# Kernel optimization log

Measured on AMD Instinct MI355X. Metric: run time of the kernel, lower is better.

The kernel has to match this reference:

```python
"""Two-layer hybrid streaming encoder trunk, one inference step for two request groups.

Layer i uses token mixer (i mod 2): even layers = multi-scale causal pooling mixer
(PoolFormer style, windows 2/4/8/16 over four channel groups), odd layers = forgetting
attention (FoX, per-frame causal, no positional encoding). Each layer is a Conformer-style
macaron: half-step SwiGLU FFN -> token mixer -> half-step SwiGLU FFN, each sub-layer
post-normalised with DeepNorm: x <- LayerNorm(alpha * x + r * f(x)), alpha = (2*DEPTH)^(1/4),
r = 1/2 for the FFNs and 1 for the mixer.

Inputs:
  x_prompt       (BATCH, SEQ, D_MODEL)            first SEQ frames of new streams (positions 0..SEQ-1)
  x_sample       (DEC_BATCH, DEC_SEQ, D_MODEL)    next frames of running streams (positions PAST_LEN..)
  state_pool     (N_POOL_LAYERS, DEC_BATCH, POOL_STATE, D_MODEL)  last 15 pooling-mixer input rows
  cache_fox_k    (N_FOX_LAYERS, DEC_BATCH, PAST_LEN, FOX_HEADS, FOX_HEAD_DIM)
  cache_fox_v    (N_FOX_LAYERS, DEC_BATCH, PAST_LEN, FOX_HEADS, FOX_HEAD_DIM)
  cache_fox_logf (N_FOX_LAYERS, DEC_BATCH, PAST_LEN, FOX_HEADS)   per-row log forget gate
  weights: ln_g/ln_b (DEPTH,3,D), ffn_w1/ffn_w3 (DEPTH,2,D,D_FF), ffn_w2 (DEPTH,2,D_FF,D),
           pool_w (N_POOL_LAYERS,4,G,G), pool_scale (N_POOL_LAYERS,D),
           fox_w_in (N_FOX_LAYERS,D,3D+H), fox_b_f (N_FOX_LAYERS,H), fox_w_o (N_FOX_LAYERS,D,D)

Returns the tuple
  (y_prompt       (BATCH, SEQ, D_MODEL),
   y_sample       (DEC_BATCH, DEC_SEQ, D_MODEL),
   pool_prompt    (N_POOL_LAYERS, BATCH, POOL_STATE, D_MODEL)      final pooling buffer of prompt streams,
   pool_sample    (N_POOL_LAYERS, DEC_BATCH, POOL_STATE, D_MODEL)  updated pooling buffer of running streams,
   k_prompt       (N_FOX_LAYERS, BATCH, SEQ, FOX_HEADS, FOX_HEAD_DIM),
   v_prompt       (N_FOX_LAYERS, BATCH, SEQ, FOX_HEADS, FOX_HEAD_DIM),
   logf_prompt    (N_FOX_LAYERS, BATCH, SEQ, FOX_HEADS),
   k_sample       (N_FOX_LAYERS, DEC_BATCH, DEC_SEQ, FOX_HEADS, FOX_HEAD_DIM),
   v_sample       (N_FOX_LAYERS, DEC_BATCH, DEC_SEQ, FOX_HEADS, FOX_HEAD_DIM),
   logf_sample    (N_FOX_LAYERS, DEC_BATCH, DEC_SEQ, FOX_HEADS))

All mixers are per-frame causal, hence also chunk-causal for CHUNK = 64.
"""
import jax, jax.numpy as jnp
from jax import lax

D_MODEL = 2048
BATCH = 1
SEQ = 16384
DEPTH = 2
DEC_BATCH = 32
DEC_SEQ = 16
PAST_LEN = 2048

N_MIXERS = 2
N_POOL_LAYERS = (DEPTH + 1) // 2
N_FOX_LAYERS = DEPTH // 2
POOL_WINDOWS = (2, 4, 8, 16)
N_POOL_GROUPS = len(POOL_WINDOWS)
POOL_GROUP = D_MODEL // N_POOL_GROUPS
POOL_STATE = max(POOL_WINDOWS) - 1
FOX_HEAD_DIM = 128
FOX_HEADS = D_MODEL // FOX_HEAD_DIM
D_FF = 4 * D_MODEL
Q_BLOCK = 128
LN_EPS = 1e-5
DN_ALPHA = (2 * DEPTH) ** 0.25
DN_BETA = (8 * DEPTH) ** -0.25
FORGET_BIAS_INIT = 3.0


def layer_norm(x, g, b):
    xf = x.astype(jnp.float32)
    mu = jnp.mean(xf, axis=-1, keepdims=True)
    var = jnp.mean(jnp.square(xf - mu), axis=-1, keepdims=True)
    return ((xf - mu) * lax.rsqrt(var + LN_EPS) * g + b).astype(x.dtype)


def swiglu(x, w1, w3, w2):
    return (jax.nn.silu(x @ w1) * (x @ w3)) @ w2


def pool_mix(x, prev, start_pos, w_grp, scale):
    """Causal multi-scale pooling. x (B,T,D), prev (B,POOL_STATE,D) = preceding input rows.
    Group g: mean over trailing window POOL_WINDOWS[g] (valid frames only) minus the frame,
    then per-group linear map and per-channel scale."""
    B, T, D = x.shape
    xr = jnp.concatenate([prev, x], axis=1)
    xe = xr.astype(jnp.float32)
    cs = jnp.concatenate([jnp.zeros_like(xe[:, :1]), jnp.cumsum(xe, axis=1)], axis=1)
    end = cs[:, POOL_STATE + 1:]
    pos = start_pos + jnp.arange(T)
    diffs = []
    for g, w in enumerate(POOL_WINDOWS):
        sl = slice(g * POOL_GROUP, (g + 1) * POOL_GROUP)
        win = end[:, :, sl] - cs[:, POOL_STATE + 1 - w:POOL_STATE + 1 - w + T, sl]
        cnt = jnp.minimum(pos + 1, w).astype(jnp.float32)[None, :, None]
        diffs.append(win / cnt - xe[:, POOL_STATE:, sl])
    d = jnp.stack(diffs, axis=2).astype(x.dtype)
    y = jnp.einsum('btgc,gcd->btgd', d, w_grp).reshape(B, T, D)
    return y * scale, xr[:, -POOL_STATE:]


def fox_project(x, w_in, b_f):
    """Single combined q/k/v/forget projection. Returns q,k,v (B,T,H,DH), logf (B,T,H) f32."""
    B, T, D = x.shape
    p = x @ w_in
    q, k, v, fl = jnp.split(p, [D, 2 * D, 3 * D], axis=-1)
    shp = (B, T, FOX_HEADS, FOX_HEAD_DIM)
    logf = jax.nn.log_sigmoid(fl.astype(jnp.float32) + b_f.astype(jnp.float32))
    return q.reshape(shp), k.reshape(shp), v.reshape(shp), logf


def fox_attend_prompt(q, k, v, logf):
    """Forgetting attention over the whole prompt, swept in 128-query blocks.
    logit[t,s] = q_t.k_s / sqrt(dh) + C[t] - C[s], C = cumsum(log f), s <= t."""
    B, S, H, DH = q.shape
    scale = DH ** -0.5
    c = jnp.cumsum(logf, axis=1)
    cT = c.transpose(0, 2, 1)
    nb = S // Q_BLOCK
    qb = q.reshape(B, nb, Q_BLOCK, H, DH).transpose(1, 0, 2, 3, 4)
    cb = cT.reshape(B, H, nb, Q_BLOCK).transpose(2, 0, 1, 3)
    kpos = jnp.arange(S)

    def block(args):
        i, qi, ci = args
        s = jnp.einsum('bqhd,bkhd->bhqk', qi, k, preferred_element_type=jnp.float32) * scale
        s = s + ci[..., None] - cT[:, :, None, :]
        qpos = i * Q_BLOCK + jnp.arange(Q_BLOCK)
        s = jnp.where(kpos[None, :] <= qpos[:, None], s, -jnp.inf)
        p = jax.nn.softmax(s, axis=-1)
        return jnp.einsum('bhqk,bkhd->bqhd', p.astype(v.dtype), v)

    o = lax.map(block, (jnp.arange(nb), qb, cb))
    return o.transpose(1, 0, 2, 3, 4).reshape(B, S, H * DH)


def fox_attend_sample(q, k_new, v_new, logf_new, k_cache, v_cache, logf_cache):
    """New frames attend to cached rows (positions 0..P-1) and to themselves causally."""
    B, T, H, DH = q.shape
    P = k_cache.shape[1]
    scale = DH ** -0.5
    k = jnp.concatenate([k_cache.astype(k_new.dtype), k_new], axis=1)
    v = jnp.concatenate([v_cache.astype(v_new.dtype), v_new], axis=1)
    lf = jnp.concatenate([logf_cache.astype(jnp.float32), logf_new], axis=1)
    cT = jnp.cumsum(lf, axis=1).transpose(0, 2, 1)
    s = jnp.einsum('bqhd,bkhd->bhqk', q, k, preferred_element_type=jnp.float32) * scale
    s = s + cT[:, :, P:, None] - cT[:, :, None, :]
    qpos = P + jnp.arange(T)
    kpos = jnp.arange(P + T)
    s = jnp.where(kpos[None, :] <= qpos[:, None], s, -jnp.inf)
    p = jax.nn.softmax(s, axis=-1)
    o = jnp.einsum('bhqk,bkhd->bqhd', p.astype(v.dtype), v)
    return o.reshape(B, T, H * DH)


def run_trunk(x, start_pos, pool_prev, fox_cache, ln_g, ln_b, ffn_w1, ffn_w3, ffn_w2,
              pool_w, pool_scale, fox_w_in, fox_b_f, fox_w_o):
    """pool_prev / fox_cache are None for first chunks (no history)."""
    B = x.shape[0]
    pool_new, k_new, v_new, lf_new = [], [], [], []
    for i in range(DEPTH):
        j = i // N_MIXERS
        h = swiglu(x, ffn_w1[i, 0], ffn_w3[i, 0], ffn_w2[i, 0])
        x = layer_norm(DN_ALPHA * x + 0.5 * h, ln_g[i, 0], ln_b[i, 0])
        if i % N_MIXERS == 0:
            prev = jnp.zeros((B, POOL_STATE, D_MODEL), x.dtype) if pool_prev is None else pool_prev[j].astype(x.dtype)
            m, st = pool_mix(x, prev, start_pos, pool_w[j], pool_scale[j])
            pool_new.append(st)
        else:
            q, k, v, lf = fox_project(x, fox_w_in[j], fox_b_f[j])
            if fox_cache is None:
                o = fox_attend_prompt(q, k, v, lf)
            else:
                ck, cv, cl = fox_cache
                o = fox_attend_sample(q, k, v, lf, ck[j], cv[j], cl[j])
            m = o @ fox_w_o[j]
            k_new.append(k)
            v_new.append(v)
            lf_new.append(lf)
        x = layer_norm(DN_ALPHA * x + m, ln_g[i, 1], ln_b[i, 1])
        h = swiglu(x, ffn_w1[i, 1], ffn_w3[i, 1], ffn_w2[i, 1])
        x = layer_norm(DN_ALPHA * x + 0.5 * h, ln_g[i, 2], ln_b[i, 2])
    return x, jnp.stack(pool_new), jnp.stack(k_new), jnp.stack(v_new), jnp.stack(lf_new)


def setup_inputs(seed: int = 0) -> dict:
    key = jax.random.key(seed)
    ks = jax.random.split(key, 20)
    f32 = jnp.float32

    def nrm(k, shape, s):
        return jax.random.normal(k, shape, f32) * s

    D, H = D_MODEL, FOX_HEADS
    x_prompt = nrm(ks[0], (BATCH, SEQ, D), 1.0)
    x_sample = nrm(ks[1], (DEC_BATCH, DEC_SEQ, D), 1.0)
    state_pool = nrm(ks[2], (N_POOL_LAYERS, DEC_BATCH, POOL_STATE, D), 1.0)
    cache_fox_k = nrm(ks[3], (N_FOX_LAYERS, DEC_BATCH, PAST_LEN, H, FOX_HEAD_DIM), 1.0)
    cache_fox_v = nrm(ks[4], (N_FOX_LAYERS, DEC_BATCH, PAST_LEN, H, FOX_HEAD_DIM), 1.0)
    cache_fox_logf = jax.nn.log_sigmoid(FORGET_BIAS_INIT + nrm(ks[5], (N_FOX_LAYERS, DEC_BATCH, PAST_LEN, H), 1.0))
    ln_g = 1.0 + nrm(ks[6], (DEPTH, 3, D), 0.02)
    ln_b = nrm(ks[7], (DEPTH, 3, D), 0.02)
    ffn_w1 = nrm(ks[8], (DEPTH, 2, D, D_FF), D ** -0.5)
    ffn_w3 = nrm(ks[9], (DEPTH, 2, D, D_FF), D ** -0.5)
    ffn_w2 = nrm(ks[10], (DEPTH, 2, D_FF, D), D_FF ** -0.5 * DN_BETA)
    pool_w = nrm(ks[11], (N_POOL_LAYERS, N_POOL_GROUPS, POOL_GROUP, POOL_GROUP), POOL_GROUP ** -0.5 * DN_BETA)
    pool_scale = 1.0 + nrm(ks[12], (N_POOL_LAYERS, D), 0.02)
    w_qk = nrm(ks[13], (N_FOX_LAYERS, D, 2 * D), D ** -0.5)
    w_v = nrm(ks[14], (N_FOX_LAYERS, D, D), D ** -0.5 * DN_BETA)
    w_f = nrm(ks[15], (N_FOX_LAYERS, D, H), D ** -0.5)
    fox_w_in = jnp.concatenate([w_qk, w_v, w_f], axis=-1)
    fox_b_f = FORGET_BIAS_INIT + nrm(ks[16], (N_FOX_LAYERS, H), 0.1)
    fox_w_o = nrm(ks[17], (N_FOX_LAYERS, D, D), D ** -0.5 * DN_BETA)
    return {"x_prompt": x_prompt, "x_sample": x_sample, "state_pool": state_pool,
            "cache_fox_k": cache_fox_k, "cache_fox_v": cache_fox_v, "cache_fox_logf": cache_fox_logf,
            "ln_g": ln_g, "ln_b": ln_b, "ffn_w1": ffn_w1, "ffn_w3": ffn_w3, "ffn_w2": ffn_w2,
            "pool_w": pool_w, "pool_scale": pool_scale, "fox_w_in": fox_w_in, "fox_b_f": fox_b_f,
            "fox_w_o": fox_w_o}


def reference(x_prompt, x_sample, state_pool, cache_fox_k, cache_fox_v, cache_fox_logf,
              ln_g, ln_b, ffn_w1, ffn_w3, ffn_w2, pool_w, pool_scale, fox_w_in, fox_b_f, fox_w_o):
    y_prompt, pool_p, k_p, v_p, lf_p = run_trunk(
        x_prompt, 0, None, None, ln_g, ln_b, ffn_w1, ffn_w3, ffn_w2,
        pool_w, pool_scale, fox_w_in, fox_b_f, fox_w_o)
    past = cache_fox_k.shape[2]
    y_sample, pool_s, k_s, v_s, lf_s = run_trunk(
        x_sample, past, state_pool, (cache_fox_k, cache_fox_v, cache_fox_logf),
        ln_g, ln_b, ffn_w1, ffn_w3, ffn_w2, pool_w, pool_scale, fox_w_in, fox_b_f, fox_w_o)
    return (y_prompt, y_sample, pool_p, pool_s, k_p, v_p, lf_p, k_s, v_s, lf_s)
```

## Files before the change

### kernel.hip

```cpp
#include <hip/hip_runtime.h>
#include <cstdio>
#include <cstdint>

#ifndef MK_SPLIT
#define MK_SPLIT 0
#endif

#define LAS __attribute__((address_space(3)))
#define GAS __attribute__((address_space(1)))
typedef unsigned short bf16;
typedef short bf16x8 __attribute__((ext_vector_type(8)));
typedef float f32x4 __attribute__((ext_vector_type(4)));
typedef float f32x2 __attribute__((ext_vector_type(2)));
typedef float f32x16 __attribute__((ext_vector_type(16)));
typedef unsigned u32x4 __attribute__((ext_vector_type(4)));
typedef unsigned u32x2 __attribute__((ext_vector_type(2)));
typedef unsigned v4u __attribute__((ext_vector_type(4)));
typedef __bf16 bf16x2_t __attribute__((ext_vector_type(2)));

constexpr int D = 2048, SEQ = 16384, NS = 512, M = SEQ + NS, FF = 8192, NH = 16, DH = 128, PAST = 2048, DECB = 32, DECT = 16, PST = 15;
constexpr int WIN_LD = 3 * D + NH;
constexpr float ALPHA = 1.41421356237309515f, LN_EPS = 1e-5f;
constexpr float LOG2E = 1.4426950408889634f;
constexpr float QSCALE = 0.08838834764831845f * 1.4426950408889634f;
// ... 4 lines not shown
constexpr size_t WS_CTL = 0, CTL_ZERO_BYTES = 1 * MiB;
constexpr size_t WS_W13 = 2 * MiB;
constexpr size_t WS_W2T = 258 * MiB;
constexpr size_t WS_WIN = 386 * MiB;
constexpr size_t WS_WO = 410 * MiB;
constexpr size_t WS_POOLT = 418 * MiB;
constexpr size_t WS_S = 420 * MiB;
constexpr size_t WS_XBF = 552 * MiB;
constexpr size_t WS_HB = 618 * MiB;
constexpr size_t WS_DB = 882 * MiB;
constexpr size_t WS_QB = 948 * MiB, WS_KB = 1014 * MiB, WS_VB = 1080 * MiB;
constexpr size_t WS_VT = 1146 * MiB;
constexpr size_t WS_OB = 1210 * MiB;
constexpr size_t WS_CL = 1276 * MiB;
constexpr size_t WS_END = 1278 * MiB;
constexpr int CW_TMO = 0, CW_BAR = 4096;

namespace pg8 {
constexpr int BM = 256, BK = 64, HALF = 128, HTB = HALF * BK * 2, STAGE_BYTES = 8 * HTB, NXCD = 8, WGM = 8;
__host__ __device__ __forceinline__ int lds_byte(int r, int c) { const int st = (r >> 4) * 2 + (c >> 5), rr = r & 15, cc = c & 31, ob = rr * 64 + cc * 2; return st * 1024 + (ob ^ (((ob >> 9) & 1) << 5)); }
__host__ __device__ __forceinline__ void stage_rc(int b, int& R, int& C) { const int st = b / 1024, sb = b % 1024, swz = sb ^ (((sb >> 9) & 1) << 5); R = (st >> 1) * 16 + swz / 64; C = (st & 1) * 32 + (swz % 64) / 2; }
__host__ __device__ __forceinline__ int perm32(int rho) { const int n = rho >> 4, i = rho & 15; return 8 * (i >> 2) + 4 * n + (i & 3); }

struct Unit { int pm, pn; };
struct Gemm { const bf16* A; const bf16* Bt; int lda, ldb, K; };

struct StaticOrder {
    int nM, nN, nwg, G, c, gdiv; unsigned gkb;
    __device__ void init(int M_, int N_, int G_, int c_, int gdiv_ = 0, unsigned gkb_ = 0) { nM = M_ / BM; nN = N_ / BM; nwg = nM * nN; G = G_; c = c_; gdiv = gdiv_; gkb = gkb_; }
    __device__ bool next(int i, Unit& u) const {
        const long L = (long)i * G + c; if (L >= nwg) return false;
// ... 60 lines not shown
        float* of = (rowb < SEQ) ? (kP + tv * (O_VP - O_KP)) : (kS + tv * (O_VS - O_KS) - (size_t)SEQ * D);
        const float sc = (t == 0) ? QSCALE : 1.0f;
#pragma unroll
        for (int ai = 0; ai < 2; ++ai)
#pragma unroll
            for (int m = 0; m < 4; ++m) { const size_t off = (size_t)(rowb + ai * HALF + m * 16) * D + col0;
#pragma unroll
                for (int bj = 0; bj < 2; ++bj) { const f32x4 v0 = acc[ai][bj][m][0], v1 = acc[ai][bj][m][1];
                    u32x4 w; w.x = cvt_pk_bf16(v0[0] * sc, v0[1] * sc); w.y = cvt_pk_bf16(v0[2] * sc, v0[3] * sc); w.z = cvt_pk_bf16(v1[0] * sc, v1[1] * sc); w.w = cvt_pk_bf16(v1[2] * sc, v1[3] * sc);
                    *(u32x4*)(ob + off + bj * HALF) = w;
                    if (t != 0) { *(f32x4*)(of + off + bj * HALF) = v0; *(f32x4*)(of + off + bj * HALF + 4) = v1; } } }
    }
};

template <class Epi, class Sched, bool ALIGN_EPI = true>
__device__ __forceinline__ void gemm_phase(LAS unsigned char* lds, const Gemm g, const Sched& S, const Epi& E) {
    const int tid = threadIdx.x, wid = __builtin_amdgcn_readfirstlane(tid >> 6), lane = tid & 63, wr = wid >> 2, wc = wid & 3, fr = lane & 15, fq = lane >> 4;
    const int K = g.K, nt = K / BK;
    unsigned voffA[2], voffB[2];
#pragma unroll
    for (int i = 0; i < 2; ++i) { int R, C; stage_rc(tid * 16 + i * 8192, R, C); const int Rb = Epi::PERM ? ((R & ~31) + perm32(R & 31)) : R;
        voffA[i] = (unsigned)(R * g.lda + C) * 2u; voffB[i] = (unsigned)(Rb * g.ldb + C) * 2u; }
    const size_t kstep = (size_t)(BK * 2);
    const size_t hstepA = (size_t)HALF * g.lda * 2, hstepB = (size_t)HALF * g.ldb * 2;
    const size_t tstepA = 2 * hstepA, tstepB = 2 * hstepB;
    const unsigned ldsw = (unsigned)wid * 1024u;
    const int aoff = lds_byte(wr * 64 + fr, fq * 8), boff = lds_byte(wc * 32 + fr, fq * 8);
#define PG8_SA(b, h) (((b) * 2 + (h)) * HTB)
#define PG8_SB(b, h) ((4 + (b) * 2 + (h)) * HTB)
#define PG8_STAGE(bufoff, gbase, voff) do { _Pragma("unroll") for (int _i = 0; _i < 2; ++_i) \
        __builtin_amdgcn_global_load_lds((const unsigned*)((const char*)(gbase) + (voff)[_i]), (LAS unsigned*)(lds + (bufoff) + ldsw + _i * 8192), 16, 0, 0); } while (0)
#define PG8_LDA(dst, b, h) do { _Pragma("unroll") for (int m = 0; m < 4; ++m) _Pragma("unroll") for (int k = 0; k < 2; ++k) dst[m][k] = *(const LAS bf16x8*)(lds + PG8_SA(b, h) + aoff + m * 2048 + k * 1024); } while (0)
// ... 86 lines not shown

#define XB_TMO      128
#define XB_XCNT(j)  (256  + 64 * (j))
#define XB_XSUB(j)  (1280 + 64 * (j))
#define XB_XGEN(j)  (2304 + 64 * (j))
#define XB_TOP      3328
#define XB_TOPGEN   3392
#define XCD_BAR_WORDS 3456
#define XB_SPIN_CAP (1u << 18)
__device__ __forceinline__ unsigned xb_ld(unsigned* p)              { return __hip_atomic_load(p, __ATOMIC_RELAXED, __HIP_MEMORY_SCOPE_AGENT); }
__device__ __forceinline__ unsigned xb_add(unsigned* p, unsigned v) { return __hip_atomic_fetch_add(p, v, __ATOMIC_RELAXED, __HIP_MEMORY_SCOPE_AGENT); }
__device__ __forceinline__ unsigned xb_xcc_id() { return (unsigned)__builtin_amdgcn_s_getreg((3 << 11) | 20) & 0xFu; }
#define XB_SPIN(cond, bar) do { unsigned _sp = 0; while (cond) { __builtin_amdgcn_s_sleep(1); \
    if ((++_sp & 255u) == 0u) { if (xb_ld(&(bar)[XB_TMO])) break; if (_sp > XB_SPIN_CAP) { atomicAdd(&(bar)[XB_TMO], 1u); break; } } } } while (0)
struct XcdBarrier { unsigned* bar; unsigned x; volatile LAS unsigned* st; };
__device__ __forceinline__ XcdBarrier xcd_barrier_post(unsigned* bar, volatile LAS unsigned* st) {
    XcdBarrier b; b.bar = bar; b.x = xb_xcc_id(); b.st = st;
    if (threadIdx.x == 0) (void)xb_add(&bar[XB_XCNT(b.x)], 1u);
    return b;
}
__device__ __forceinline__ void xcd_barrier_complete(unsigned* bar, unsigned x, unsigned& nloc, unsigned& nx) {
    const unsigned G = gridDim.x * gridDim.y * gridDim.z;
    unsigned sum, cnt, mine, sp = 0u;
    for (;;) {
        sum = 0u; cnt = 0u; mine = 0u;
#pragma unroll
        for (unsigned j = 0; j < 16; ++j) { const unsigned c = xb_ld(&bar[XB_XCNT(j)]); sum += c; cnt += (c > 0u) ? 1u : 0u; mine = (j == x) ? c : mine; }
        if (sum == G) break;
        __builtin_amdgcn_s_sleep(1);
        if ((++sp & 255u) == 0u) { if (xb_ld(&bar[XB_TMO])) break; if (sp > XB_SPIN_CAP) { atomicAdd(&bar[XB_TMO], 1u); break; } }
    }
    nloc = mine > 0u ? mine : 1u; nx = cnt > 0u ? cnt : 1u;
}
__device__ __forceinline__ void xcd_barrier(const XcdBarrier& b) {
    asm volatile("s_waitcnt vmcnt(0)" ::: "memory");
    __syncthreads();
    if (threadIdx.x == 0) {
        unsigned* bar = b.bar;
        __builtin_amdgcn_s_waitcnt(0);
        unsigned nloc = b.st[0], nx = b.st[1];
        if (nloc == 0u) { xcd_barrier_complete(bar, b.x, nloc, nx); b.st[0] = nloc; b.st[1] = nx; }
        const unsigned old = xb_add(&bar[XB_XSUB(b.x)], 1u);
        const unsigned gen = old / nloc;
        if (old + 1u == (gen + 1u) * nloc) {
            __builtin_amdgcn_fence(__ATOMIC_RELEASE, "agent");
            asm volatile("s_waitcnt vmcnt(0)" ::: "memory");
            const unsigned og = xb_add(&bar[XB_TOP], 1u);
            const unsigned tg = og / nx;
            if (og + 1u == (tg + 1u) * nx) xb_add(&bar[XB_TOPGEN], 1u);
            else XB_SPIN(xb_ld(&bar[XB_TOPGEN]) == tg, bar);
            __builtin_amdgcn_fence(__ATOMIC_ACQUIRE, "agent");
            xb_add(&bar[XB_XGEN(b.x)], 1u);
// ... 1 lines not shown
        } else {
            XB_SPIN(xb_ld(&bar[XB_XGEN(b.x)]) == gen, bar);
            __builtin_amdgcn_fence(__ATOMIC_ACQUIRE, "agent");
            asm volatile("s_waitcnt vmcnt(0)" ::: "memory");
        }
    }
    __syncthreads();
}

struct Frame {
    LAS unsigned char* lds;
    int tid, lane, wave, vcu, G;
    const float *xP, *xS, *spool, *cK, *cV, *cLF, *lng, *lnb, *w1, *w3, *w2, *poolw, *pools, *win, *bfg, *wo;
    float* out;
    bf16 *W13, *W2T, *WIN, *WO, *POOLT, *XBF, *HB, *DB, *QB, *KB, *VB, *VT, *OB;
    float *S, *CL;
};

__device__ __forceinline__ float wave_sum(float v) {
#pragma unroll
    for (int o = 1; o < 64; o <<= 1) v += __shfl_xor(v, o);
    return v;
}

__device__ __forceinline__ void p0_transpose_item(const float* W, int ldw, int Kd, bf16* WT, int k0, int n0, int drow0, LAS float* scr, int lane) {
#pragma unroll 8
    for (int i = 0; i < 32; ++i) { const int kk = 2 * i + (lane >> 5); scr[kk * 33 + (lane & 31)] = W[(size_t)(k0 + kk) * ldw + n0 + (lane & 31)]; }
    LDS_WAIT(); asm volatile("" ::: "memory");
    const int c = lane & 7;
#pragma unroll
    for (int j = 0; j < 4; ++j) { const int n = (lane >> 3) + 8 * j; const LAS float* s = scr + (8 * c) * 33 + n;
// ... 144 lines not shown
    return incl - v;
}

__device__ __forceinline__ void scan_vt_pass(Frame& F) {
    if (F.vcu < NH) {
        const int h = F.vcu; const float* lf = F.out + O_LP;
        LAS float* buf = (LAS float*)(F.lds + RING_OFF);
        const int t0 = 32 * F.tid; float tot = 0.f;
#pragma unroll 8
        for (int e = 0; e < 32; ++e) tot += lf[(size_t)(t0 + e) * NH + h];
        float run = block_excl_scan(tot, buf, F.tid);
#pragma unroll 8
        for (int e = 0; e < 32; ++e) { run += lf[(size_t)(t0 + e) * NH + h]; F.CL[(size_t)h * SEQ + t0 + e] = run * LOG2E; }
        __syncthreads();
    }
    LAS unsigned* T = (LAS unsigned*)(F.lds + RING_OFF);
    constexpr int NIT = NH * (SEQ / 64);
    for (int it = F.vcu; it < NIT; it += F.G) {
        const int h = it & 15, sb = it >> 4, s0 = sb * 64;
#pragma unroll
        for (int i = 0; i < 2; ++i) { const int cidx = F.tid + 512 * i, s = cidx >> 4, dc = cidx & 15;
            const u32x4 v = *(const GAS u32x4*)(F.VB + (size_t)(s0 + s) * D + h * DH + 8 * dc);
            LAS unsigned* p = T + s * 65 + 4 * dc; p[0] = v.x; p[1] = v.y; p[2] = v.z; p[3] = v.w; }
        __syncthreads();
#pragma unroll
        for (int i = 0; i < 2; ++i) { const int cidx = F.tid + 512 * i, d = cidx >> 3, sc = cidx & 7;
            const LAS unsigned short* ps = (const LAS unsigned short*)T + d;
            unsigned e[8];
#pragma unroll
            for (int j = 0; j < 8; ++j) e[j] = ps[(size_t)(8 * sc + j) * 130];
// ... 11 lines not shown
    LAS unsigned char* lds = F.lds + RING_OFF;
    const int tid = F.tid, w = F.wave, lane = F.lane, c = lane & 31, hh = lane >> 5;
    const int q0 = 256 * qb + 32 * w, qrow = q0 + c;
    bf16x8 qf[8];
    { const bf16* Qp = F.QB + (size_t)qrow * D + h * DH + 8 * hh;
#pragma unroll
      for (int ch = 0; ch < 8; ++ch) qf[ch] = *(const GAS bf16x8*)(Qp + 16 * ch); }
    const float cq = F.CL[(size_t)h * SEQ + qrow];
    f32x16 o[4];
#pragma unroll
    for (int db = 0; db < 4; ++db)
#pragma unroll
        for (int i = 0; i < 16; ++i) o[db][i] = 0.f;
    float m = -1e30f, lsum = 0.f;
    const int ntiles = 4 * qb + 4, tmax = 4 * qb + (w >> 1);
    const int kr0 = tid >> 4, kc = tid & 15;
    const int vd0 = tid >> 3, vc = tid & 7;
    const unsigned char* wsb = (const unsigned char*)F.S - WS_S;
    const unsigned koff = (unsigned)WS_KB + (unsigned)((kr0 * D + h * DH + 8 * kc) * 2);
    const unsigned voff = (unsigned)WS_VT + (unsigned)(((h * DH + vd0) * SEQ + 8 * vc) * 2);
    const unsigned coff = (unsigned)WS_CL + (unsigned)((h * SEQ + (tid & 63)) * 4);
    u32x4 kst[2], vst[2]; float cst = 0.f;
#define AT_LOAD(kt) do { const unsigned _k0 = 64u * (unsigned)(kt); \
        kst[0] = *(const GAS u32x4*)(wsb + (koff + _k0 * (D * 2))); kst[1] = *(const GAS u32x4*)(wsb + (koff + _k0 * (D * 2) + 32 * D * 2)); \
        vst[0] = *(const GAS u32x4*)(wsb + (voff + _k0 * 2)); vst[1] = *(const GAS u32x4*)(wsb + (voff + _k0 * 2 + 64 * SEQ * 2)); \
        if (tid < 64) cst = *(const GAS float*)(wsb + (coff + _k0 * 4)); } while (0)
#define AT_WRITE(buf) do { LAS unsigned char* _kb = lds + AT_K + (buf) * 16384; LAS unsigned char* _vb = lds + AT_V + (buf) * 16384; \
        *(LAS u32x4*)(_kb + kswz(kr0, 16 * kc)) = kst[0]; *(LAS u32x4*)(_kb + kswz(kr0 + 32, 16 * kc)) = kst[1]; \
        { const int _f = (vd0 >> 1) & 15; LAS unsigned char* _r = _vb + vd0 * 128; \
          *(LAS u32x2*)(_r + (((2 * vc) ^ _f) << 3)) = (u32x2){vst[0].x, vst[0].y}; *(LAS u32x2*)(_r + (((2 * vc + 1) ^ _f) << 3)) = (u32x2){vst[0].z, vst[0].w}; } \
        { const int _d = vd0 + 64, _f = (_d >> 1) & 15; LAS unsigned char* _r = _vb + _d * 128; \
          *(LAS u32x2*)(_r + (((2 * vc) ^ _f) << 3)) = (u32x2){vst[1].x, vst[1].y}; *(LAS u32x2*)(_r + (((2 * vc + 1) ^ _f) << 3)) = (u32x2){vst[1].z, vst[1].w}; } \
        if (tid < 64) *(LAS float*)(lds + AT_C + (buf) * 256 + tid * 4) = cst; } while (0)
    AT_LOAD(0); AT_WRITE(0); __syncthreads();
    for (int kt = 0; kt < ntiles; ++kt) {
        const int buf = kt & 1;
        if (kt + 1 < ntiles) AT_LOAD(kt + 1);
        if (kt <= tmax) {
            const LAS unsigned char* Kb = lds + AT_K + buf * 16384; const LAS unsigned char* Vb = lds + AT_V + buf * 16384; const LAS unsigned char* Cb = lds + AT_C + buf * 256;
            f32x16 s0, s1;
#pragma unroll
            for (int i = 0; i < 16; ++i) { s0[i] = 0.f; s1[i] = 0.f; }
            const LAS unsigned char* Kr = Kb + c * 256;
            const int kx = (c & 7) << 4;
#pragma unroll
            for (int ch = 0; ch < 8; ++ch) {
                const int co = ((32 * (ch & 3) + 16 * hh) ^ kx) + 128 * (ch >> 2);
                const bf16x8 k0 = *(const LAS bf16x8*)(Kr + co);
                const bf16x8 k1 = *(const LAS bf16x8*)(Kr + co + 8192);
                s0 = MFMA32(k0, qf[ch], s0); s1 = MFMA32(k1, qf[ch], s1);
                if (ch & 1) __builtin_amdgcn_sched_barrier(0);
            }
#pragma unroll
            for (int g = 0; g < 4; ++g) {
                const f32x4 cb0 = *(const LAS f32x4*)(Cb + (8 * g + 4 * hh) * 4), cb1 = *(const LAS f32x4*)(Cb + (32 + 8 * g + 4 * hh) * 4);
#pragma unroll
                for (int e = 0; e < 4; ++e) { s0[4 * g + e] += cq - cb0[e]; s1[4 * g + e] += cq - cb1[e]; }
            }
            if (64 * kt + 63 > q0) {
#pragma unroll
                for (int i = 0; i < 16; ++i) { const int key = 64 * kt + (i & 3) + 8 * (i >> 2) + 4 * hh;
                    if (key > qrow) s0[i] = -INFINITY; if (key + 32 > qrow) s1[i] = -INFINITY; }
            }
            float mx = s0[0];
#pragma unroll
            for (int i = 1; i < 16; ++i) mx = fmaxf(mx, s0[i]);
#pragma unroll
            for (int i = 0; i < 16; ++i) mx = fmaxf(mx, s1[i]);
            mx = fmaxf(mx, __shfl_xor(mx, 32));
            const float mnew = fmaxf(m, mx), alpha = __builtin_amdgcn_exp2f(m - mnew); m = mnew;
            float ps = 0.f;
#pragma unroll
            for (int i = 0; i < 16; ++i) { s0[i] = __builtin_amdgcn_exp2f(s0[i] - mnew); s1[i] = __builtin_amdgcn_exp2f(s1[i] - mnew); ps += s0[i] + s1[i]; }
            lsum = lsum * alpha + ps;
#pragma unroll
            for (int db = 0; db < 4; ++db)
#pragma unroll
                for (int i = 0; i < 16; ++i) o[db][i] *= alpha;
            bf16x8 pf[2][2];
#pragma unroll
            for (int s2 = 0; s2 < 2; ++s2) {
                u32x4 a, b;
                a.x = cvtpk(s0[8 * s2 + 0], s0[8 * s2 + 1]); a.y = cvtpk(s0[8 * s2 + 2], s0[8 * s2 + 3]); a.z = cvtpk(s0[8 * s2 + 4], s0[8 * s2 + 5]); a.w = cvtpk(s0[8 * s2 + 6], s0[8 * s2 + 7]);
                b.x = cvtpk(s1[8 * s2 + 0], s1[8 * s2 + 1]); b.y = cvtpk(s1[8 * s2 + 2], s1[8 * s2 + 3]); b.z = cvtpk(s1[8 * s2 + 4], s1[8 * s2 + 5]); b.w = cvtpk(s1[8 * s2 + 6], s1[8 * s2 + 7]);
                pf[0][s2] = __builtin_bit_cast(bf16x8, a); pf[1][s2] = __builtin_bit_cast(bf16x8, b);
            }
#pragma unroll
            for (int db = 0; db < 4; ++db) {
                const int f = (c >> 1) & 15; const LAS unsigned char* rowb = Vb + c * 128 + db * 4096;
#pragma unroll
                for (int kb = 0; kb < 2; ++kb)
#pragma unroll
                    for (int s2 = 0; s2 < 2; ++s2) {
                        const int g0 = 8 * kb + 4 * s2 + hh;
                        const u32x2 lo = *(const LAS u32x2*)(rowb + ((g0 ^ f) << 3)), hi = *(const LAS u32x2*)(rowb + (((g0 + 2) ^ f) << 3));
                        const u32x4 vv = (u32x4){lo.x, lo.y, hi.x, hi.y};
                        o[db] = MFMA32(__builtin_bit_cast(bf16x8, vv), pf[kb][s2], o[db]);
                    }
                __builtin_amdgcn_sched_barrier(0);
            }
        }
        if (kt + 1 < ntiles) AT_WRITE(buf ^ 1);
        __syncthreads();
    }
#undef AT_LOAD
#undef AT_WRITE
    const float ltot = lsum + __shfl_xor(lsum, 32), inv = 1.0f / ltot;
    bf16* Op = F.OB + (size_t)qrow * D + h * DH;
#pragma unroll
    for (int db = 0; db < 4; ++db)
#pragma unroll
        for (int g = 0; g < 4; ++g) {
            u32x2 wv; wv.x = cvtpk(o[db][4 * g] * inv, o[db][4 * g + 1] * inv); wv.y = cvtpk(o[db][4 * g + 2] * inv, o[db][4 * g + 3] * inv);
            *(GAS u32x2*)(Op + 32 * db + 8 * g + 4 * hh) = wv;
        }
}

constexpr int SA_CS = 0;
constexpr int SA_SCAN = 8448;
constexpr int SA_P = 12800;
constexpr int SA_A = 29184;
// ... 116 lines not shown
            float L = 0.f, ov = 0.f;
#pragma unroll
            for (int ww = 0; ww < 8; ++ww) { const float sc = __builtin_amdgcn_exp2f(Mb[ww * 16 + q] - mx); L += Lb[ww * 16 + q] * sc; ov += Ob[(ww * 16 + q) * 128 + d] * sc; }
            F.OB[(size_t)(SEQ + b * DECT + q) * D + h * DH + d] = (bf16)f2bf(ov / L);
        }
        __syncthreads();
    }
}

constexpr int NPHASE = 21;
struct Args { const float* in[16]; float* out; unsigned char* ws; int ph_lo, ph_hi; };
__global__ void __launch_bounds__(NWAVES * 64, 2) trunk_fwd(Args args) {
    extern __shared__ __attribute__((aligned(16))) unsigned char lds[];
    Frame F;
    F.lds = (LAS unsigned char*)lds;
    F.tid = threadIdx.x; F.lane = F.tid & 63; F.wave = __builtin_amdgcn_readfirstlane(F.tid >> 6);
    F.G = gridDim.x; { const int bx = blockIdx.x; F.vcu = (F.G % 8 == 0) ? (bx % 8) * (F.G / 8) + bx / 8 : bx; }
    unsigned char* ws = args.ws;
    F.xP = args.in[0]; F.xS = args.in[1]; F.spool = args.in[2]; F.cK = args.in[3]; F.cV = args.in[4]; F.cLF = args.in[5]; F.lng = args.in[6]; F.lnb = args.in[7];
    F.w1 = args.in[8]; F.w3 = args.in[9]; F.w2 = args.in[10]; F.poolw = args.in[11]; F.pools = args.in[12]; F.win = args.in[13]; F.bfg = args.in[14]; F.wo = args.in[15];
    F.out = args.out;
    F.W13 = (bf16*)(ws + WS_W13); F.W2T = (bf16*)(ws + WS_W2T); F.WIN = (bf16*)(ws + WS_WIN); F.WO = (bf16*)(ws + WS_WO); F.POOLT = (bf16*)(ws + WS_POOLT);
    F.S = (float*)(ws + WS_S); F.XBF = (bf16*)(ws + WS_XBF); F.HB = (bf16*)(ws + WS_HB); F.DB = (bf16*)(ws + WS_DB);
    F.QB = (bf16*)(ws + WS_QB); F.KB = (bf16*)(ws + WS_KB); F.VB = (bf16*)(ws + WS_VB); F.VT = (bf16*)(ws + WS_VT); F.OB = (bf16*)(ws + WS_OB); F.CL = (float*)(ws + WS_CL);
    for (int u = F.tid; u < (LDS_BYTES - LDSCTL_OFF) / 4; u += NWAVES * 64) ((LAS unsigned*)(F.lds + LDSCTL_OFF))[u] = 0u;
    __syncthreads();
    volatile LAS unsigned* MISC = (volatile LAS unsigned*)(F.lds + MISC_OFF);
    XcdBarrier bar; bar.bar = (unsigned*)(ws + WS_CTL) + CW_BAR; bar.x = 0; bar.st = nullptr;
    if (!MK_SPLIT) bar = xcd_barrier_post((unsigned*)(ws + WS_CTL) + CW_BAR, MISC + 8);
    const int lo = args.ph_lo, hi = args.ph_hi;
#ifdef ONLY_PHASE
#define IN(k) ((k) == ONLY_PHASE && lo <= (k) && (k) < hi)
#else
#define IN(k) (lo <= (k) && (k) < hi)
#endif
#define SEAM(k) do { if (IN(k) && IN((k) + 1)) xcd_barrier(bar); } while (0)
#define UP_PHASE(k, f) if (IN(k)) { pg8::Gemm g{F.XBF, F.W13 + (size_t)(f) * 2 * FF * D, D, D, D}; pg8::StaticOrder S; S.init(M, 2 * FF, F.G, (int)blockIdx.x); \
        pg8::EpiSwiglu E{F.HB}; pg8::gemm_phase<pg8::EpiSwiglu, pg8::StaticOrder>(F.lds + RING_OFF, g, S, E); } SEAM(k)
#define DOWN_PHASE(k, f, sp, ss) if (IN(k)) { pg8::Gemm g{F.HB, F.W2T + (size_t)(f) * D * FF, FF, FF, FF}; pg8::StaticOrder S; S.init(M, D, F.G, (int)blockIdx.x); \
        pg8::EpiResid E{F.S, (sp), (ss), 0.5f, nullptr}; pg8::gemm_phase<pg8::EpiResid, pg8::StaticOrder>(F.lds + RING_OFF, g, S, E); } SEAM(k)

    if (IN(0)) { p0_prologue(F); } SEAM(0);
    UP_PHASE(1, 0);
    DOWN_PHASE(2, 0, F.xP, F.xS);
    if (IN(3)) { ln_pass<false, true, false, false>(F, F.lng + 0 * D, F.lnb + 0 * D); } SEAM(3);
    if (IN(4)) { pool_pass(F); } SEAM(4);
    if (IN(5)) { pg8::Gemm g{F.DB, F.POOLT, D, 512, 512}; pg8::StaticOrder S; S.init(M, D, F.G, (int)blockIdx.x, 2, 512 * 2);
        pg8::EpiResid E{F.S, F.S, F.S + (size_t)SEQ * D, 1.0f, F.pools}; pg8::gemm_phase<pg8::EpiResid, pg8::StaticOrder>(F.lds + RING_OFF, g, S, E); } SEAM(5);
    if (IN(6)) { ln_pass<true, false, false, false>(F, F.lng + 1 * D, F.lnb + 1 * D); } SEAM(6);
    UP_PHASE(7, 1);
    DOWN_PHASE(8, 1, F.S, F.S + (size_t)SEQ * D);
    if (IN(9)) { ln_pass<true, false, false, false>(F, F.lng + 2 * D, F.lnb + 2 * D); } SEAM(9);
    UP_PHASE(10, 2);
    DOWN_PHASE(11, 2, F.S, F.S + (size_t)SEQ * D);
    if (IN(12)) { ln_pass<true, false, true, false>(F, F.lng + 3 * D, F.lnb + 3 * D); } SEAM(12);
    if (IN(13)) { pg8::Gemm g{F.XBF, F.WIN, D, D, D}; pg8::StaticOrder S; S.init(M, 3 * D, F.G, (int)blockIdx.x);
        pg8::EpiQKV E{F.QB, (size_t)(WS_KB - WS_QB) / 2, F.out + O_KP, F.out + O_KS}; pg8::gemm_phase<pg8::EpiQKV, pg8::StaticOrder>(F.lds + RING_OFF, g, S, E); } SEAM(13);
    if (IN(14)) { scan_vt_pass(F); } SEAM(14);
    if (IN(15)) {
#if !defined(ATT_ONLY) || ATT_ONLY == 1
        for (int p = F.vcu; p < NH * 32; p += F.G) { const int h = p >> 5, x = p & 31;
            for (int half = 0; half < 2; ++half) attn_prompt_unit(F, h, half ? 63 - x : x); }
#endif
#if !defined(ATT_ONLY) || ATT_ONLY == 2
        for (int u = F.vcu; u < DECB * NH; u += F.G) attn_sample_unit(F, u >> 4, u & 15);
#endif
    } SEAM(15);
    if (IN(16)) { pg8::Gemm g{F.OB, F.WO, D, D, D}; pg8::StaticOrder S; S.init(M, D, F.G, (int)blockIdx.x);
        pg8::EpiResid E{F.S, F.S, F.S + (size_t)SEQ * D, 1.0f, nullptr}; pg8::gemm_phase<pg8::EpiResid, pg8::StaticOrder>(F.lds + RING_OFF, g, S, E); } SEAM(16);
    if (IN(17)) { ln_pass<true, false, false, false>(F, F.lng + 4 * D, F.lnb + 4 * D); } SEAM(17);
    UP_PHASE(18, 3);
    DOWN_PHASE(19, 3, F.S, F.S + (size_t)SEQ * D);
    if (IN(20)) { ln_pass<false, false, false, true>(F, F.lng + 5 * D, F.lnb + 5 * D); }
#undef IN
#undef SEAM
#undef UP_PHASE
#undef DOWN_PHASE
}

extern "C" void kernel_launch(void* const* d_in, const int* in_sizes, int n_in, void* d_out, int out_size, void* d_ws, size_t ws_size, hipStream_t stream) {
    static int grid = 0;
    if (grid == 0) {
        if (n_in != 16 || (size_t)out_size != O_END || ws_size < WS_END) { fprintf(stderr, "kernel_launch: unexpected shapes (n_in %d, out %d, ws %zu)\n", n_in, out_size, ws_size); grid = -1; return; }
        int dev = 0, cus = 0, per_cu = 0;
// ... 19 lines not shown
```

Baseline: 9.314 ms.

## Skip decayed key tiles in prompt FoX attention via reverse scan and norm bound

Computes a per-head maximum key norm during the scan pass. Prompt attention then walks key tiles from newest to oldest and stops once a Cauchy-Schwarz bound plus the cumulative forget-gate decay says remaining tiles cannot exceed the running max by the threshold. The K and V staging is split so V loads overlap the QK MFMAs, and the output rescale is skipped when alpha is 1. Thread and lane ids are recomputed after each seam to ease register pressure. The threshold of 40 in log2 units makes the result approximate, so accuracy depends on how fast the gates decay.

```diff
diff --git a/kernel.hip b/kernel.hip
--- a/kernel.hip
+++ b/kernel.hip
@@ -42,7 +42,8 @@
 constexpr size_t WS_OB = 1210 * MiB;
 constexpr size_t WS_CL = 1276 * MiB;
 constexpr size_t WS_END = 1278 * MiB;
-constexpr int CW_TMO = 0, CW_BAR = 4096;
+constexpr int CW_TMO = 0, CW_BAR = 4096, CW_KMAX = 8192;
+constexpr float SKIP_THR = 40.0f;
 
 namespace pg8 {
 constexpr int BM = 256, BK = 64, HALF = 128, HTB = HALF * BK * 2, STAGE_BYTES = 8 * HTB, NXCD = 8, WGM = 8;
@@ -133,8 +134,8 @@
 };
 
 template <class Epi, class Sched, bool ALIGN_EPI = true>
-__device__ __forceinline__ void gemm_phase(LAS unsigned char* lds, const Gemm g, const Sched& S, const Epi& E) {
-    const int tid = threadIdx.x, wid = __builtin_amdgcn_readfirstlane(tid >> 6), lane = tid & 63, wr = wid >> 2, wc = wid & 3, fr = lane & 15, fq = lane >> 4;
+__device__ __forceinline__ void gemm_phase(LAS unsigned char* lds, const Gemm g, const Sched& S, const Epi& E, const int tid) {
+    const int wid = __builtin_amdgcn_readfirstlane(tid >> 6), lane = tid & 63, wr = wid >> 2, wc = wid & 3, fr = lane & 15, fq = lane >> 4;
     const int K = g.K, nt = K / BK;
     unsigned voffA[2], voffB[2];
 #pragma unroll
@@ -251,9 +252,9 @@
 #define XB_SPIN(cond, bar) do { unsigned _sp = 0; while (cond) { __builtin_amdgcn_s_sleep(1); \
     if ((++_sp & 255u) == 0u) { if (xb_ld(&(bar)[XB_TMO])) break; if (_sp > XB_SPIN_CAP) { atomicAdd(&(bar)[XB_TMO], 1u); break; } } } } while (0)
 struct XcdBarrier { unsigned* bar; unsigned x; volatile LAS unsigned* st; };
-__device__ __forceinline__ XcdBarrier xcd_barrier_post(unsigned* bar, volatile LAS unsigned* st) {
+__device__ __forceinline__ XcdBarrier xcd_barrier_post(unsigned* bar, volatile LAS unsigned* st, const int tid) {
     XcdBarrier b; b.bar = bar; b.x = xb_xcc_id(); b.st = st;
-    if (threadIdx.x == 0) (void)xb_add(&bar[XB_XCNT(b.x)], 1u);
+    if (tid == 0) (void)xb_add(&bar[XB_XCNT(b.x)], 1u);
     return b;
 }
 __device__ __forceinline__ void xcd_barrier_complete(unsigned* bar, unsigned x, unsigned& nloc, unsigned& nx) {
@@ -269,10 +270,10 @@
     }
     nloc = mine > 0u ? mine : 1u; nx = cnt > 0u ? cnt : 1u;
 }
-__device__ __forceinline__ void xcd_barrier(const XcdBarrier& b) {
+__device__ __forceinline__ void xcd_barrier(const XcdBarrier& b, const int tid) {
     asm volatile("s_waitcnt vmcnt(0)" ::: "memory");
     __syncthreads();
-    if (threadIdx.x == 0) {
+    if (tid == 0) {
         unsigned* bar = b.bar;
         __builtin_amdgcn_s_waitcnt(0);
         unsigned nloc = b.st[0], nx = b.st[1];
@@ -304,7 +305,7 @@
     const float *xP, *xS, *spool, *cK, *cV, *cLF, *lng, *lnb, *w1, *w3, *w2, *poolw, *pools, *win, *bfg, *wo;
     float* out;
     bf16 *W13, *W2T, *WIN, *WO, *POOLT, *XBF, *HB, *DB, *QB, *KB, *VB, *VT, *OB;
-    float *S, *CL;
+    float *S, *CL; unsigned* ctl;
 };
 
 __device__ __forceinline__ float wave_sum(float v) {
@@ -479,6 +480,23 @@
         for (int e = 0; e < 32; ++e) { run += lf[(size_t)(t0 + e) * NH + h]; F.CL[(size_t)h * SEQ + t0 + e] = run * LOG2E; }
         __syncthreads();
     }
+    {
+        const int gw = F.vcu * NWAVES + F.wave, NGW = F.G * NWAVES;
+        float rmax[4] = {0.f, 0.f, 0.f, 0.f};
+        for (int row = gw; row < SEQ; row += NGW) {
+            const GAS u32x4* kp = (const GAS u32x4*)(F.KB + (size_t)row * D) + F.lane;
+#pragma unroll
+            for (int j = 0; j < 4; ++j) { const u32x4 v = kp[64 * j]; float s = 0.f;
+                s += bf_lo(v.x) * bf_lo(v.x) + bf_hi(v.x) * bf_hi(v.x); s += bf_lo(v.y) * bf_lo(v.y) + bf_hi(v.y) * bf_hi(v.y);
+                s += bf_lo(v.z) * bf_lo(v.z) + bf_hi(v.z) * bf_hi(v.z); s += bf_lo(v.w) * bf_lo(v.w) + bf_hi(v.w) * bf_hi(v.w);
+                s += __shfl_xor(s, 1); s += __shfl_xor(s, 2); s += __shfl_xor(s, 4); s += __shfl_xor(s, 8);
+                rmax[j] = fmaxf(rmax[j], s); }
+        }
+        if ((F.lane & 15) == 0) {
+#pragma unroll
+            for (int j = 0; j < 4; ++j) atomicMax(F.ctl + CW_KMAX + (F.lane >> 4) + 4 * j, __float_as_uint(rmax[j]));
+        }
+    }
     LAS unsigned* T = (LAS unsigned*)(F.lds + RING_OFF);
     constexpr int NIT = NH * (SEQ / 64);
     for (int it = F.vcu; it < NIT; it += F.G) {
@@ -520,6 +538,17 @@
         for (int i = 0; i < 16; ++i) o[db][i] = 0.f;
     float m = -1e30f, lsum = 0.f;
     const int ntiles = 4 * qb + 4, tmax = 4 * qb + (w >> 1);
+    float bnd;
+    { float qn2 = 0.f;
+#pragma unroll
+      for (int ch = 0; ch < 8; ++ch) { const u32x4 qq = __builtin_bit_cast(u32x4, qf[ch]);
+          qn2 += bf_lo(qq.x) * bf_lo(qq.x) + bf_hi(qq.x) * bf_hi(qq.x); qn2 += bf_lo(qq.y) * bf_lo(qq.y) + bf_hi(qq.y) * bf_hi(qq.y);
+          qn2 += bf_lo(qq.z) * bf_lo(qq.z) + bf_hi(qq.z) * bf_hi(qq.z); qn2 += bf_lo(qq.w) * bf_lo(qq.w) + bf_hi(qq.w) * bf_hi(qq.w); }
+      qn2 += __shfl_xor(qn2, 32);
+      const float kmax2 = __uint_as_float(__hip_atomic_load(F.ctl + CW_KMAX + h, __ATOMIC_RELAXED, __HIP_MEMORY_SCOPE_AGENT));
+      bnd = sqrtf(qn2 * kmax2) * 1.001f + SKIP_THR; }
+    bool done = false;
+    LAS unsigned* flags = (LAS unsigned*)(lds + AT_C + 512);
     const int kr0 = tid >> 4, kc = tid & 15;
     const int vd0 = tid >> 3, vc = tid & 7;
     const unsigned char* wsb = (const unsigned char*)F.S - WS_S;
@@ -527,24 +556,29 @@
     const unsigned voff = (unsigned)WS_VT + (unsigned)(((h * DH + vd0) * SEQ + 8 * vc) * 2);
     const unsigned coff = (unsigned)WS_CL + (unsigned)((h * SEQ + (tid & 63)) * 4);
     u32x4 kst[2], vst[2]; float cst = 0.f;
-#define AT_LOAD(kt) do { const unsigned _k0 = 64u * (unsigned)(kt); \
+#define AT_LOADK(kt) do { const unsigned _k0 = 64u * (unsigned)(kt); \
         kst[0] = *(const GAS u32x4*)(wsb + (koff + _k0 * (D * 2))); kst[1] = *(const GAS u32x4*)(wsb + (koff + _k0 * (D * 2) + 32 * D * 2)); \
-        vst[0] = *(const GAS u32x4*)(wsb + (voff + _k0 * 2)); vst[1] = *(const GAS u32x4*)(wsb + (voff + _k0 * 2 + 64 * SEQ * 2)); \
         if (tid < 64) cst = *(const GAS float*)(wsb + (coff + _k0 * 4)); } while (0)
-#define AT_WRITE(buf) do { LAS unsigned char* _kb = lds + AT_K + (buf) * 16384; LAS unsigned char* _vb = lds + AT_V + (buf) * 16384; \
+#define AT_LOADV(kt) do { const unsigned _k0 = 64u * (unsigned)(kt); \
+        vst[0] = *(const GAS u32x4*)(wsb + (voff + _k0 * 2)); vst[1] = *(const GAS u32x4*)(wsb + (voff + _k0 * 2 + 64 * SEQ * 2)); } while (0)
+#define AT_WRITEK(buf) do { LAS unsigned char* _kb = lds + AT_K + (buf) * 16384; \
         *(LAS u32x4*)(_kb + kswz(kr0, 16 * kc)) = kst[0]; *(LAS u32x4*)(_kb + kswz(kr0 + 32, 16 * kc)) = kst[1]; \
+        if (tid < 64) *(LAS float*)(lds + AT_C + (buf) * 256 + tid * 4) = cst; } while (0)
+#define AT_WRITEV(buf) do { LAS unsigned char* _vb = lds + AT_V + (buf) * 16384; \
         { const int _f = (vd0 >> 1) & 15; LAS unsigned char* _r = _vb + vd0 * 128; \
           *(LAS u32x2*)(_r + (((2 * vc) ^ _f) << 3)) = (u32x2){vst[0].x, vst[0].y}; *(LAS u32x2*)(_r + (((2 * vc + 1) ^ _f) << 3)) = (u32x2){vst[0].z, vst[0].w}; } \
         { const int _d = vd0 + 64, _f = (_d >> 1) & 15; LAS unsigned char* _r = _vb + _d * 128; \
-          *(LAS u32x2*)(_r + (((2 * vc) ^ _f) << 3)) = (u32x2){vst[1].x, vst[1].y}; *(LAS u32x2*)(_r + (((2 * vc + 1) ^ _f) << 3)) = (u32x2){vst[1].z, vst[1].w}; } \
-        if (tid < 64) *(LAS float*)(lds + AT_C + (buf) * 256 + tid * 4) = cst; } while (0)
-    AT_LOAD(0); AT_WRITE(0); __syncthreads();
-    for (int kt = 0; kt < ntiles; ++kt) {
-        const int buf = kt & 1;
-        if (kt + 1 < ntiles) AT_LOAD(kt + 1);
-        if (kt <= tmax) {
-            const LAS unsigned char* Kb = lds + AT_K + buf * 16384; const LAS unsigned char* Vb = lds + AT_V + buf * 16384; const LAS unsigned char* Cb = lds + AT_C + buf * 256;
-            f32x16 s0, s1;
+          *(LAS u32x2*)(_r + (((2 * vc) ^ _f) << 3)) = (u32x2){vst[1].x, vst[1].y}; *(LAS u32x2*)(_r + (((2 * vc + 1) ^ _f) << 3)) = (u32x2){vst[1].z, vst[1].w}; } } while (0)
+    AT_LOADK(ntiles - 1); AT_LOADV(ntiles - 1); AT_WRITEK(0); AT_WRITEV(0); __syncthreads();
+    int it = 0;
+    for (int kt = ntiles - 1; kt >= 0; --kt, ++it) {
+        const int buf = it & 1;
+        const bool active = !done && kt <= tmax;
+        f32x16 s0, s1;
+        if (kt > 0) AT_LOADK(kt - 1);
+        __builtin_amdgcn_sched_barrier(0);
+        if (active) {
+            const LAS unsigned char* Kb = lds + AT_K + buf * 16384;
 #pragma unroll
             for (int i = 0; i < 16; ++i) { s0[i] = 0.f; s1[i] = 0.f; }
             const LAS unsigned char* Kr = Kb + c * 256;
@@ -555,8 +589,14 @@
                 const bf16x8 k0 = *(const LAS bf16x8*)(Kr + co);
                 const bf16x8 k1 = *(const LAS bf16x8*)(Kr + co + 8192);
                 s0 = MFMA32(k0, qf[ch], s0); s1 = MFMA32(k1, qf[ch], s1);
-                if (ch & 1) __builtin_amdgcn_sched_barrier(0);
-            }
+                __builtin_amdgcn_sched_barrier(0);
+            }
+        }
+        __builtin_amdgcn_sched_barrier(0);
+        if (kt > 0) { AT_WRITEK(buf ^ 1); AT_LOADV(kt - 1); }
+        __builtin_amdgcn_sched_barrier(0);
+        if (active) {
+            const LAS unsigned char* Vb = lds + AT_V + buf * 16384; const LAS unsigned char* Cb = lds + AT_C + buf * 256;
 #pragma unroll
             for (int g = 0; g < 4; ++g) {
                 const f32x4 cb0 = *(const LAS f32x4*)(Cb + (8 * g + 4 * hh) * 4), cb1 = *(const LAS f32x4*)(Cb + (32 + 8 * g + 4 * hh) * 4);
@@ -579,10 +619,12 @@
 #pragma unroll
             for (int i = 0; i < 16; ++i) { s0[i] = __builtin_amdgcn_exp2f(s0[i] - mnew); s1[i] = __builtin_amdgcn_exp2f(s1[i] - mnew); ps += s0[i] + s1[i]; }
             lsum = lsum * alpha + ps;
-#pragma unroll
-            for (int db = 0; db < 4; ++db)
-#pragma unroll
-                for (int i = 0; i < 16; ++i) o[db][i] *= alpha;
+            if (!__all(alpha == 1.0f)) {
+#pragma unroll
+                for (int db = 0; db < 4; ++db)
+#pragma unroll
+                    for (int i = 0; i < 16; ++i) o[db][i] *= alpha;
+            }
             bf16x8 pf[2][2];
 #pragma unroll
             for (int s2 = 0; s2 < 2; ++s2) {
@@ -605,12 +647,19 @@
                     }
                 __builtin_amdgcn_sched_barrier(0);
             }
-        }
-        if (kt + 1 < ntiles) AT_WRITE(buf ^ 1);
+            if (kt > 0) { const float edge = *(const GAS float*)(wsb + ((unsigned)WS_CL + (unsigned)((h * SEQ + 64 * kt - 1) * 4))); done = __all(bnd + (cq - edge) < m); }
+        }
+        __builtin_amdgcn_sched_barrier(0);
+        if (lane == 0) flags[buf * 8 + w] = done ? 1u : 0u;
+        if (kt > 0) AT_WRITEV(buf ^ 1);
         __syncthreads();
-    }
-#undef AT_LOAD
-#undef AT_WRITE
+        { const u32x4 f0 = *(const LAS u32x4*)(flags + buf * 8), f1 = *(const LAS u32x4*)(flags + buf * 8 + 4);
+          if ((f0.x & f0.y & f0.z & f0.w & f1.x & f1.y & f1.z & f1.w) != 0u) break; }
+    }
+#undef AT_LOADK
+#undef AT_LOADV
+#undef AT_WRITEK
+#undef AT_WRITEV
     const float ltot = lsum + __shfl_xor(lsum, 32), inv = 1.0f / ltot;
     bf16* Op = F.OB + (size_t)qrow * D + h * DH;
 #pragma unroll
@@ -757,12 +806,14 @@
     extern __shared__ __attribute__((aligned(16))) unsigned char lds[];
     Frame F;
     F.lds = (LAS unsigned char*)lds;
-    F.tid = threadIdx.x; F.lane = F.tid & 63; F.wave = __builtin_amdgcn_readfirstlane(F.tid >> 6);
+    const int wave_s = __builtin_amdgcn_readfirstlane((int)threadIdx.x >> 6);
+#define REFRESH() do { unsigned _z = 0u; asm volatile("" : "+s"(_z)); const int _l = (int)__builtin_amdgcn_mbcnt_hi(~0u, __builtin_amdgcn_mbcnt_lo(~0u, _z)); F.lane = _l; F.wave = wave_s; F.tid = wave_s * 64 + _l; } while (0)
+    REFRESH();
     F.G = gridDim.x; { const int bx = blockIdx.x; F.vcu = (F.G % 8 == 0) ? (bx % 8) * (F.G / 8) + bx / 8 : bx; }
     unsigned char* ws = args.ws;
     F.xP = args.in[0]; F.xS = args.in[1]; F.spool = args.in[2]; F.cK = args.in[3]; F.cV = args.in[4]; F.cLF = args.in[5]; F.lng = args.in[6]; F.lnb = args.in[7];
     F.w1 = args.in[8]; F.w3 = args.in[9]; F.w2 = args.in[10]; F.poolw = args.in[11]; F.pools = args.in[12]; F.win = args.in[13]; F.bfg = args.in[14]; F.wo = args.in[15];
-    F.out = args.out;
+    F.out = args.out; F.ctl = (unsigned*)(ws + WS_CTL);
     F.W13 = (bf16*)(ws + WS_W13); F.W2T = (bf16*)(ws + WS_W2T); F.WIN = (bf16*)(ws + WS_WIN); F.WO = (bf16*)(ws + WS_WO); F.POOLT = (bf16*)(ws + WS_POOLT);
     F.S = (float*)(ws + WS_S); F.XBF = (bf16*)(ws + WS_XBF); F.HB = (bf16*)(ws + WS_HB); F.DB = (bf16*)(ws + WS_DB);
     F.QB = (bf16*)(ws + WS_QB); F.KB = (bf16*)(ws + WS_KB); F.VB = (bf16*)(ws + WS_VB); F.VT = (bf16*)(ws + WS_VT); F.OB = (bf16*)(ws + WS_OB); F.CL = (float*)(ws + WS_CL);
@@ -770,18 +821,18 @@
     __syncthreads();
     volatile LAS unsigned* MISC = (volatile LAS unsigned*)(F.lds + MISC_OFF);
     XcdBarrier bar; bar.bar = (unsigned*)(ws + WS_CTL) + CW_BAR; bar.x = 0; bar.st = nullptr;
-    if (!MK_SPLIT) bar = xcd_barrier_post((unsigned*)(ws + WS_CTL) + CW_BAR, MISC + 8);
+    if (!MK_SPLIT) bar = xcd_barrier_post((unsigned*)(ws + WS_CTL) + CW_BAR, MISC + 8, F.tid);
     const int lo = args.ph_lo, hi = args.ph_hi;
 #ifdef ONLY_PHASE
 #define IN(k) ((k) == ONLY_PHASE && lo <= (k) && (k) < hi)
 #else
 #define IN(k) (lo <= (k) && (k) < hi)
 #endif
-#define SEAM(k) do { if (IN(k) && IN((k) + 1)) xcd_barrier(bar); } while (0)
+#define SEAM(k) do { if (IN(k) && IN((k) + 1)) xcd_barrier(bar, F.tid); REFRESH(); } while (0)
 #define UP_PHASE(k, f) if (IN(k)) { pg8::Gemm g{F.XBF, F.W13 + (size_t)(f) * 2 * FF * D, D, D, D}; pg8::StaticOrder S; S.init(M, 2 * FF, F.G, (int)blockIdx.x); \
-        pg8::EpiSwiglu E{F.HB}; pg8::gemm_phase<pg8::EpiSwiglu, pg8::StaticOrder>(F.lds + RING_OFF, g, S, E); } SEAM(k)
+        pg8::EpiSwiglu E{F.HB}; pg8::gemm_phase<pg8::EpiSwiglu, pg8::StaticOrder>(F.lds + RING_OFF, g, S, E, F.tid); } SEAM(k)
 #define DOWN_PHASE(k, f, sp, ss) if (IN(k)) { pg8::Gemm g{F.HB, F.W2T + (size_t)(f) * D * FF, FF, FF, FF}; pg8::StaticOrder S; S.init(M, D, F.G, (int)blockIdx.x); \
-        pg8::EpiResid E{F.S, (sp), (ss), 0.5f, nullptr}; pg8::gemm_phase<pg8::EpiResid, pg8::StaticOrder>(F.lds + RING_OFF, g, S, E); } SEAM(k)
+        pg8::EpiResid E{F.S, (sp), (ss), 0.5f, nullptr}; pg8::gemm_phase<pg8::EpiResid, pg8::StaticOrder>(F.lds + RING_OFF, g, S, E, F.tid); } SEAM(k)
 
     if (IN(0)) { p0_prologue(F); } SEAM(0);
     UP_PHASE(1, 0);
@@ -789,7 +840,7 @@
     if (IN(3)) { ln_pass<false, true, false, false>(F, F.lng + 0 * D, F.lnb + 0 * D); } SEAM(3);
     if (IN(4)) { pool_pass(F); } SEAM(4);
     if (IN(5)) { pg8::Gemm g{F.DB, F.POOLT, D, 512, 512}; pg8::StaticOrder S; S.init(M, D, F.G, (int)blockIdx.x, 2, 512 * 2);
-        pg8::EpiResid E{F.S, F.S, F.S + (size_t)SEQ * D, 1.0f, F.pools}; pg8::gemm_phase<pg8::EpiResid, pg8::StaticOrder>(F.lds + RING_OFF, g, S, E); } SEAM(5);
+        pg8::EpiResid E{F.S, F.S, F.S + (size_t)SEQ * D, 1.0f, F.pools}; pg8::gemm_phase<pg8::EpiResid, pg8::StaticOrder>(F.lds + RING_OFF, g, S, E, F.tid); } SEAM(5);
     if (IN(6)) { ln_pass<true, false, false, false>(F, F.lng + 1 * D, F.lnb + 1 * D); } SEAM(6);
     UP_PHASE(7, 1);
     DOWN_PHASE(8, 1, F.S, F.S + (size_t)SEQ * D);
@@ -798,7 +849,7 @@
     DOWN_PHASE(11, 2, F.S, F.S + (size_t)SEQ * D);
     if (IN(12)) { ln_pass<true, false, true, false>(F, F.lng + 3 * D, F.lnb + 3 * D); } SEAM(12);
     if (IN(13)) { pg8::Gemm g{F.XBF, F.WIN, D, D, D}; pg8::StaticOrder S; S.init(M, 3 * D, F.G, (int)blockIdx.x);
-        pg8::EpiQKV E{F.QB, (size_t)(WS_KB - WS_QB) / 2, F.out + O_KP, F.out + O_KS}; pg8::gemm_phase<pg8::EpiQKV, pg8::StaticOrder>(F.lds + RING_OFF, g, S, E); } SEAM(13);
+        pg8::EpiQKV E{F.QB, (size_t)(WS_KB - WS_QB) / 2, F.out + O_KP, F.out + O_KS}; pg8::gemm_phase<pg8::EpiQKV, pg8::StaticOrder>(F.lds + RING_OFF, g, S, E, F.tid); } SEAM(13);
     if (IN(14)) { scan_vt_pass(F); } SEAM(14);
     if (IN(15)) {
 #if !defined(ATT_ONLY) || ATT_ONLY == 1
@@ -810,7 +861,7 @@
 #endif
     } SEAM(15);
     if (IN(16)) { pg8::Gemm g{F.OB, F.WO, D, D, D}; pg8::StaticOrder S; S.init(M, D, F.G, (int)blockIdx.x);
-        pg8::EpiResid E{F.S, F.S, F.S + (size_t)SEQ * D, 1.0f, nullptr}; pg8::gemm_phase<pg8::EpiResid, pg8::StaticOrder>(F.lds + RING_OFF, g, S, E); } SEAM(16);
+        pg8::EpiResid E{F.S, F.S, F.S + (size_t)SEQ * D, 1.0f, nullptr}; pg8::gemm_phase<pg8::EpiResid, pg8::StaticOrder>(F.lds + RING_OFF, g, S, E, F.tid); } SEAM(16);
     if (IN(17)) { ln_pass<true, false, false, false>(F, F.lng + 4 * D, F.lnb + 4 * D); } SEAM(17);
     UP_PHASE(18, 3);
     DOWN_PHASE(19, 3, F.S, F.S + (size_t)SEQ * D);
```

Measured after the change: 7.993 ms. 14.2% less time.
